# Optimization experiments

Hardware: AMD Instinct MI355X
Metric: run time of the kernel (lower is better)

Reference implementation:

```python
"""Two-layer hybrid decoder trunk (interleaved + parallel token mixers).

Layer 0 (even): pre-RMSNorm -> ONE combined input projection whose columns are
  partitioned into [q | k | v | forget-gate logits] for 8 forgetting-attention
  (FoX) heads and [B gate | C gate | x_in] for 512 short-conv channels (8 groups
  of 64); FoX heads run causal softmax attention with a cumulative log-forget-gate
  logit bias swept in 128-query blocks; the short-conv branch computes
  B * conv3(C * x_in) with a causal depthwise width-3 convolution; both outputs
  are concatenated and mapped by ONE output projection; residual add.
Layer 1 (odd): pre-RMSNorm -> multi-scale causal pooling mixer (4 channel groups,
  trailing mean over 2/4/8/16 positions minus the token itself, per-group linear
  map, per-channel scale); residual add.
Every layer: pre-RMSNorm -> squared-ReLU MLP (d_ff = 4 * D_MODEL); residual add.
Final RMSNorm.

Input  x: (BATCH, SEQ, D_MODEL) float32
Output  : (BATCH, SEQ, D_MODEL)
"""
import jax, jax.numpy as jnp
from jax import lax

D_MODEL = 1024
BATCH = 4
SEQ = 8192
DEPTH = 2

HEAD_DIM = 64
ATTN_WIDTH = D_MODEL // 2
N_HEADS_A = ATTN_WIDTH // HEAD_DIM
Q_BLOCK = 128
CONV_CH = D_MODEL // 2
CONV_K = 3
POOL_WINDOWS = (2, 4, 8, 16)
POOL_GROUPS = len(POOL_WINDOWS)
POOL_CG = D_MODEL // POOL_GROUPS
D_FF = 4 * D_MODEL
RMS_EPS = 1e-6
MIX_IN = 3 * ATTN_WIDTH + N_HEADS_A + 3 * CONV_CH
MIX_OUT = ATTN_WIDTH + CONV_CH


def rms_norm(x, g):
    xf = x.astype(jnp.float32)
    y = xf * lax.rsqrt(jnp.mean(xf * xf, axis=-1, keepdims=True) + RMS_EPS)
    return (y * g.astype(jnp.float32)).astype(x.dtype)


def forgetting_attention(q, k, v, f_logit):
    b, s, h, dh = q.shape
    nblk = s // Q_BLOCK
    log_f = jax.nn.log_sigmoid(f_logit.astype(jnp.float32))
    cum = jnp.cumsum(log_f, axis=1)
    cum_k = cum.transpose(0, 2, 1)
    q_blocks = q.reshape(b, nblk, Q_BLOCK, h, dh).transpose(1, 0, 2, 3, 4)
    cum_q_blocks = cum.reshape(b, nblk, Q_BLOCK, h).transpose(1, 0, 3, 2)
    q_pos = jnp.arange(s).reshape(nblk, Q_BLOCK)
    k_pos = jnp.arange(s)
    scale = dh ** -0.5
    neg = jnp.finfo(jnp.float32).min

    def one_block(args):
        qi, cqi, pi = args
        logits = jnp.einsum('bqhd,bkhd->bhqk', qi, k).astype(jnp.float32) * scale
        logits = logits + cqi[..., None] - cum_k[:, :, None, :]
        mask = k_pos[None, :] <= pi[:, None]
        logits = jnp.where(mask, logits, neg)
        p = jax.nn.softmax(logits, axis=-1)
        return jnp.einsum('bhqk,bkhd->bqhd', p.astype(v.dtype), v)

    out = lax.map(one_block, (q_blocks, cum_q_blocks, q_pos))
    return out.transpose(1, 0, 2, 3, 4).reshape(b, s, h * dh)


def causal_dwconv3(u, w):
    s = u.shape[1]
    up = jnp.pad(u, ((0, 0), (CONV_K - 1, 0), (0, 0)))
    return w[0] * up[:, 0:s] + w[1] * up[:, 1:s + 1] + w[2] * up[:, 2:s + 2]


def attn_conv_mixer(h, w_in, b_f, conv_w, w_out):
    b, s, _ = h.shape
    proj = h @ w_in
    a = ATTN_WIDTH
    splits = [a, 2 * a, 3 * a, 3 * a + N_HEADS_A,
              3 * a + N_HEADS_A + CONV_CH, 3 * a + N_HEADS_A + 2 * CONV_CH]
    q, k, v, f_logit, b_gate, c_gate, x_in = jnp.split(proj, splits, axis=-1)
    shp = (b, s, N_HEADS_A, HEAD_DIM)
    att = forgetting_attention(q.reshape(shp), k.reshape(shp), v.reshape(shp), f_logit + b_f)
    conv = b_gate * causal_dwconv3(c_gate * x_in, conv_w)
    return jnp.concatenate([att, conv], axis=-1) @ w_out


def causal_mean_pool_minus_self(u, window):
    s = u.shape[1]
    uf = u.astype(jnp.float32)
    cs = jnp.pad(jnp.cumsum(uf, axis=1), ((0, 0), (1, 0), (0, 0)))
    lagged = jnp.pad(cs, ((0, 0), (window - 1, 0), (0, 0)))[:, :s]
    count = jnp.minimum(jnp.arange(1, s + 1), window).astype(jnp.float32)[None, :, None]
    return ((cs[:, 1:] - lagged) / count - uf).astype(u.dtype)


def pool_mixer(h, pool_w, pool_scale):
    b, s, d = h.shape
    groups = jnp.split(h, POOL_GROUPS, axis=-1)
    pooled = jnp.stack([causal_mean_pool_minus_self(g, w) for g, w in zip(groups, POOL_WINDOWS)],
                       axis=2)
    y = jnp.einsum('bsgc,gcd->bsgd', pooled, pool_w).reshape(b, s, d)
    return y * pool_scale


def sq_relu_mlp(h, w_up, w_down):
    return jnp.square(jax.nn.relu(h @ w_up)) @ w_down


def setup_inputs(seed: int = 0) -> dict:
    key = jax.random.key(seed)
    ks = jax.random.split(key, 20)
    f32 = jnp.float32

    def nrm(k, shape, scale):
        return jax.random.normal(k, shape, f32) * scale

    def gain(k):
        return 1.0 + 0.05 * jax.random.normal(k, (D_MODEL,), f32)

    return {
        "x": jax.random.normal(ks[0], (BATCH, SEQ, D_MODEL), f32),
        "norm_mix_0": gain(ks[1]),
        "w_in_0": nrm(ks[2], (D_MODEL, MIX_IN), D_MODEL ** -0.5),
        "b_f_0": 2.0 + 0.5 * jax.random.normal(ks[3], (N_HEADS_A,), f32),
        "conv_w_0": nrm(ks[4], (CONV_K, CONV_CH), CONV_K ** -0.5),
        "w_out_0": nrm(ks[5], (MIX_OUT, D_MODEL), MIX_OUT ** -0.5),
        "norm_ffn_0": gain(ks[6]),
        "w_up_0": nrm(ks[7], (D_MODEL, D_FF), D_MODEL ** -0.5),
        "w_down_0": nrm(ks[8], (D_FF, D_MODEL), D_FF ** -0.5),
        "norm_mix_1": gain(ks[9]),
        "pool_w_1": nrm(ks[10], (POOL_GROUPS, POOL_CG, POOL_CG), POOL_CG ** -0.5),
        "pool_scale_1": 1.0 + 0.05 * jax.random.normal(ks[11], (D_MODEL,), f32),
        "norm_ffn_1": gain(ks[12]),
        "w_up_1": nrm(ks[13], (D_MODEL, D_FF), D_MODEL ** -0.5),
        "w_down_1": nrm(ks[14], (D_FF, D_MODEL), D_FF ** -0.5),
        "final_norm": gain(ks[15]),
    }


def reference(x, norm_mix_0, w_in_0, b_f_0, conv_w_0, w_out_0, norm_ffn_0, w_up_0, w_down_0,
              norm_mix_1, pool_w_1, pool_scale_1, norm_ffn_1, w_up_1, w_down_1, final_norm):
    mix_params = [(norm_mix_0, w_in_0, b_f_0, conv_w_0, w_out_0),
                  (norm_mix_1, pool_w_1, pool_scale_1)]
    ffn_params = [(norm_ffn_0, w_up_0, w_down_0), (norm_ffn_1, w_up_1, w_down_1)]
    h = x
    for i in range(DEPTH):
        mp = mix_params[i]
        if i % 2 == 0:
            h = h + attn_conv_mixer(rms_norm(h, mp[0]), *mp[1:])
        else:
            h = h + pool_mixer(rms_norm(h, mp[0]), *mp[1:])
        g, w_up, w_down = ffn_params[i]
        h = h + sq_relu_mlp(rms_norm(h, g), w_up, w_down)
    return rms_norm(h, final_norm)
```

## Files before the change

### kernel.hip

```cpp
#ifndef MK_N_LAUNCHES
#define MK_N_LAUNCHES 1
#endif
#include <hip/hip_runtime.h>
#include <hip/hip_cooperative_groups.h>
#include <cstdio>
#include <cstdint>
namespace cg = cooperative_groups;
namespace pg8 {
#define PG8_LAS __attribute__((address_space(3)))
typedef unsigned short bf16_t;
typedef short bf16x8 __attribute__((ext_vector_type(8)));
typedef float f32x4 __attribute__((ext_vector_type(4)));
typedef unsigned u32x4 __attribute__((ext_vector_type(4)));
constexpr int BM = 256, BK = 64, HALF = 128, HTB = HALF * BK * 2  , STAGE_BYTES = 8 * HTB, NXCD = 8, WGM = 8;

__host__ __device__ __forceinline__ int lds_byte(int r, int c) { const int st = (r >> 4) * 2 + (c >> 5), rr = r & 15, cc = c & 31, ob = rr * 64 + cc * 2; return st * 1024 + (ob ^ (((ob >> 9) & 1) << 5)); }
__host__ __device__ __forceinline__ void stage_rc(int b, int& R, int& C) { const int st = b / 1024, sb = b % 1024, swz = sb ^ (((sb >> 9) & 1) << 5); R = (st >> 1) * 16 + swz / 64; C = (st & 1) * 32 + (swz % 64) / 2; }
__host__ __device__ __forceinline__ int perm32(int rho) { const int n = rho >> 4, i = rho & 15; return 8 * (i >> 2) + 4 * n + (i & 3); }

struct Unit { int pm, pn; };
struct Gemm { const bf16_t* A; const bf16_t* Bt; int M, N, K; size_t a_pn_stride; };

struct StaticOrder {
    int nM, nN, nwg, G, c;
    __host__ __device__ void init(int M, int N, int G_, int c_) { nM = M / BM; nN = N / BM; nwg = nM * nN; G = G_; c = c_; }
    __host__ __device__ bool next(int i, Unit& u) const {
        const long L = (long)i * G + c; if (L >= nwg) return false;
        int wgid = (int)L; { const int q = nwg / NXCD, r = nwg % NXCD, xcd = wgid % NXCD, off = wgid / NXCD; wgid = (xcd < r ? xcd * (q + 1) : r * (q + 1) + (xcd - r) * q) + off; }
        const int nig = WGM * nN, gid = wgid / nig, fm = gid * WGM, gsz = (nM - fm) < WGM ? (nM - fm) : WGM;
        u.pm = fm + ((wgid % nig) % gsz); u.pn = (wgid % nig) / gsz; return true;
    }
    __device__ __forceinline__ void a_ready(const Unit&) const {}
    __device__ __forceinline__ void done(const Unit&) const {}
};

__device__ __forceinline__ unsigned cvt_pk_bf16(float lo, float hi) { unsigned r; asm volatile("v_cvt_pk_bf16_f32 %0, %1, %2" : "=v"(r) : "v"(lo), "v"(hi)); return r; }
typedef float f32x2 __attribute__((ext_vector_type(2)));
typedef unsigned u32x2 __attribute__((ext_vector_type(2)));
constexpr float RMS_EPS_F = 1e-6f;

struct EpiBf16 {
    static constexpr bool PERM = true, AFTER_DRAIN = false;
    bf16_t* O; int ldc; int split_cols; size_t split_stride; float scale0;
    unsigned* part;
    __device__ __forceinline__ void operator()(const f32x4 (&acc)[2][2][4][2], const Unit& u, int wr, int wc, int fr, int fq) const {
        const int row0 = u.pm * BM + wr * 64 + fr; int colt = u.pn * BM; bf16_t* base = O;
        float sc = 1.f; { const int t = colt / split_cols; base += (size_t)t * split_stride; colt -= t * split_cols; if (t == 0) sc = scale0; }
        const int col0 = colt + wc * 32 + 8 * fq;
        if (u.pn * BM < 2 * split_cols) {
            const int tq = (u.pn * BM) / split_cols;
#pragma unroll
            for (int ai = 0; ai < 2; ++ai) { float mx[2] = {0.f, 0.f};
#pragma unroll
                for (int m = 0; m < 4; ++m)
#pragma unroll
                    for (int bj = 0; bj < 2; ++bj) { const f32x4 a0 = acc[ai][bj][m][0] * sc, a1 = acc[ai][bj][m][1] * sc;
                        float p = ((a0[0] * a0[0] + a0[1] * a0[1]) + (a0[2] * a0[2] + a0[3] * a0[3])) + ((a1[0] * a1[0] + a1[1] * a1[1]) + (a1[2] * a1[2] + a1[3] * a1[3]));
                        p += __shfl_xor(p, 16); p += __shfl_xor(p, 32); mx[bj] = fmaxf(mx[bj], p); }
                const int rt = u.pm * BM + ai * HALF + wr * 64, bb = rt >> 13, tile = (rt & 8191) >> 6;
#pragma unroll
                for (int bj = 0; bj < 2; ++bj) { float x = mx[bj]; x = fmaxf(x, __shfl_xor(x, 1)); x = fmaxf(x, __shfl_xor(x, 2)); x = fmaxf(x, __shfl_xor(x, 4)); x = fmaxf(x, __shfl_xor(x, 8));
                    const int head = colt / 64 + 2 * bj + (wc >> 1);
                    if (fr == 0 && fq == 0) atomicMax(part + (((tq * 32 + bb * 8 + head) * 2 + (wc & 1)) * 128 + tile), __float_as_uint(x)); } }
        }
#pragma unroll
        for (int ai = 0; ai < 2; ++ai)
#pragma unroll
            for (int m = 0; m < 4; ++m) { bf16_t* rowp = base + (size_t)(row0 + ai * HALF + m * 16) * ldc + col0;
#pragma unroll
                for (int bj = 0; bj < 2; ++bj) { f32x4 v0 = acc[ai][bj][m][0] * sc, v1 = acc[ai][bj][m][1] * sc;
                    u32x4 w; w.x = cvt_pk_bf16(v0[0], v0[1]); w.y = cvt_pk_bf16(v0[2], v0[3]); w.z = cvt_pk_bf16(v1[0], v1[1]); w.w = cvt_pk_bf16(v1[2], v1[3]);
                    *(u32x4*)(rowp + bj * HALF) = w; } }
    }
};
struct EpiSqRelu {
    static constexpr bool PERM = true, AFTER_DRAIN = false;
    bf16_t* O; int ldc; const float* stats;
    __device__ __forceinline__ void operator()(const f32x4 (&acc)[2][2][4][2], const Unit& u, int wr, int wc, int fr, int fq) const {
        const int row0 = u.pm * BM + wr * 64 + fr; const int col0 = u.pn * BM + wc * 32 + 8 * fq;
#pragma unroll
        for (int ai = 0; ai < 2; ++ai)
#pragma unroll
            for (int m = 0; m < 4; ++m) { const int row = row0 + ai * HALF + m * 16;
                const f32x4 p = *(const f32x4*)(stats + (size_t)row * 16 + 4 * fq); float s = (p[0] + p[1]) + (p[2] + p[3]);
                s += __shfl_xor(s, 16); s += __shfl_xor(s, 32);
                const float rs = __builtin_amdgcn_rsqf(s * (1.0f / 1024.0f) + RMS_EPS_F);
                bf16_t* rowp = O + (size_t)row * ldc + col0;
#pragma unroll
                for (int bj = 0; bj < 2; ++bj) { f32x4 v0 = acc[ai][bj][m][0], v1 = acc[ai][bj][m][1];
#pragma unroll
                    for (int e = 0; e < 4; ++e) { float a = fmaxf(v0[e], 0.f) * rs, b = fmaxf(v1[e], 0.f) * rs; v0[e] = a * a; v1[e] = b * b; }
                    u32x4 w; w.x = cvt_pk_bf16(v0[0], v0[1]); w.y = cvt_pk_bf16(v0[2], v0[3]); w.z = cvt_pk_bf16(v1[0], v1[1]); w.w = cvt_pk_bf16(v1[2], v1[3]);
                    *(u32x4*)(rowp + bj * HALF) = w; } }
    }
};
template <bool WBF, bool CSC> struct EpiRes {
    static constexpr bool PERM = false, AFTER_DRAIN = false;
    const float* base; float* out; bf16_t* outb; const float* cscale; float* stats; int ldc;
    __device__ __forceinline__ void operator()(const f32x4 (&acc)[2][2][4][2], const Unit& u, int wr, int wc, int fr, int fq) const {
        const int col0 = u.pn * BM + wc * 32 + 4 * fq;
#pragma unroll
        for (int ai = 0; ai < 2; ++ai)
#pragma unroll
            for (int m = 0; m < 4; ++m) { const int r = u.pm * BM + ai * HALF + wr * 64 + m * 16 + fr; const size_t off = (size_t)r * ldc + col0; float s = 0.f;
#pragma unroll
                for (int bj = 0; bj < 2; ++bj)
#pragma unroll
                    for (int n = 0; n < 2; ++n) { const f32x4 bs = *(const f32x4*)(base + off + bj * HALF + n * 16); f32x4 v = acc[ai][bj][m][n]; if (CSC) v = v * *(const f32x4*)(cscale + col0 + bj * HALF + n * 16);
                        const f32x4 o = bs + v; *(f32x4*)(out + off + bj * HALF + n * 16) = o; s += (o[0] * o[0] + o[1] * o[1]) + (o[2] * o[2] + o[3] * o[3]);
                        if (WBF) { u32x2 w; w.x = cvt_pk_bf16(o[0], o[1]); w.y = cvt_pk_bf16(o[2], o[3]); *(u32x2*)(outb + off + bj * HALF + n * 16) = w; } }
                s += __shfl_xor(s, 16); s += __shfl_xor(s, 32);
                if (fq == 0) stats[(size_t)r * 16 + u.pn * 4 + wc] = s;
                asm volatile("" ::: "memory"); }
    }
};

template <class Epi, class Sched, bool ALIGN_EPI = false, bool SP2 = false>
__device__ __forceinline__ void gemm_phase(PG8_LAS unsigned char* lds, const Gemm g, const Sched& S, const Epi& E) {
    int tid_ = threadIdx.x; asm volatile("" : "+v"(tid_));
    const int tid = tid_, wid = __builtin_amdgcn_readfirstlane(tid >> 6), lane = tid & 63, wr = wid >> 2, wc = wid & 3, fr = lane & 15, fq = lane >> 4;
    const int K = g.K, nt = K / BK;
    unsigned voffA[2], voffB[2];
#pragma unroll
    for (int i = 0; i < 2; ++i) { int R, C; stage_rc(tid * 16 + i * 8192, R, C); const int Rb = Epi::PERM ? ((R & ~31) + perm32(R & 31)) : R;
        voffA[i] = (unsigned)(R * K + C) * 2u; voffB[i] = (unsigned)(Rb * K + C) * 2u; }
    const size_t kstep = (size_t)(BK * 2);
    const size_t hstep = (size_t)HALF * K * 2;
    const size_t tstep = 2 * hstep;
    const unsigned ldsw = (unsigned)wid * 1024u;
    const int aoff = lds_byte(wr * 64 + fr, fq * 8), boff = lds_byte(wc * 32 + fr, fq * 8);
#define PG8_SA(b, h) (((b) * 2 + (h)) * HTB)
#define PG8_SB(b, h) ((4 + (b) * 2 + (h)) * HTB)
#define PG8_STAGE(bufoff, gbase, voff) do { _Pragma("unroll") for (int _i = 0; _i < 2; ++_i) \
        __builtin_amdgcn_global_load_lds((const unsigned*)((const char*)(gbase) + (voff)[_i]), (PG8_LAS unsigned*)(lds + (bufoff) + ldsw + _i * 8192), 16, 0, 0); } while (0)
#define PG8_LDA(dst, b, h) do { _Pragma("unroll") for (int m = 0; m < 4; ++m) _Pragma("unroll") for (int k = 0; k < 2; ++k) dst[m][k] = *(const PG8_LAS bf16x8*)(lds + PG8_SA(b, h) + aoff + m * 2048 + k * 1024); } while (0)
#define PG8_LDB(dst, b, h) do { _Pragma("unroll") for (int n = 0; n < 2; ++n) _Pragma("unroll") for (int k = 0; k < 2; ++k) dst[n][k] = *(const PG8_LAS bf16x8*)(lds + PG8_SB(b, h) + boff + n * 2048 + k * 1024); } while (0)
#define PG8_MMA(ai, bj, At, Bt) do { __builtin_amdgcn_s_setprio(1); _Pragma("unroll") for (int m = 0; m < 4; ++m) _Pragma("unroll") for (int n = 0; n < 2; ++n) _Pragma("unroll") for (int k = 0; k < 2; ++k) \
        acc[ai][bj][m][n] = __builtin_amdgcn_mfma_f32_16x16x32_bf16(Bt[n][k], At[m][k], acc[ai][bj][m][n], 0, 0, 0); __builtin_amdgcn_s_setprio(0); } while (0)
#define PG8_WAIT_V(n) asm volatile("s_waitcnt vmcnt(" #n ")" ::: "memory")
#define PG8_WAIT_L(n) asm volatile("s_waitcnt lgkmcnt(" #n ")" ::: "memory")
#define PG8_BAR __builtin_amdgcn_s_barrier()
#define PG8_SCHED __builtin_amdgcn_sched_barrier(0)
    Unit cur, nxt; int ui = 0;
    if (!S.next(0, cur)) return;
    f32x4 acc[2][2][4][2];
#pragma unroll
    for (int a = 0; a < 2; ++a)
#pragma unroll
        for (int b = 0; b < 2; ++b)
#pragma unroll
            for (int m = 0; m < 4; ++m)
#pragma unroll
                for (int n = 0; n < 2; ++n) acc[a][b][m][n] = (f32x4){0.f, 0.f, 0.f, 0.f};
    bf16x8 At[4][2], B0[2][2], B1[2][2];
    const char* cA = (const char*)g.A + (size_t)cur.pm * tstep + (size_t)cur.pn * g.a_pn_stride; const char* cB = (const char*)g.Bt + (size_t)cur.pn * tstep;
    S.a_ready(cur);
    if constexpr (SP2) {
        PG8_STAGE(PG8_SB(0, 0), cB, voffB); PG8_STAGE(PG8_SB(0, 1), cB + hstep, voffB); PG8_STAGE(PG8_SA(0, 0), cA, voffA); PG8_STAGE(PG8_SA(0, 1), cA + hstep, voffA);
        if (wr == 1) PG8_BAR;
        PG8_WAIT_V(2); PG8_BAR;
        PG8_STAGE(PG8_SB(1, 0), cB + kstep, voffB); PG8_STAGE(PG8_SA(1, 0), cA + kstep, voffA); PG8_STAGE(PG8_SB(1, 1), cB + hstep + kstep, voffB);
        PG8_WAIT_V(6); PG8_BAR;
    } else {
        PG8_STAGE(PG8_SB(0, 0), cB, voffB); PG8_STAGE(PG8_SA(0, 0), cA, voffA); PG8_STAGE(PG8_SB(0, 1), cB + hstep, voffB); PG8_STAGE(PG8_SA(0, 1), cA + hstep, voffA);
        if (wr == 1) PG8_BAR;
        PG8_WAIT_V(4); PG8_BAR;
        PG8_STAGE(PG8_SB(1, 0), cB + kstep, voffB); PG8_STAGE(PG8_SA(1, 0), cA + kstep, voffA); PG8_STAGE(PG8_SB(1, 1), cB + hstep + kstep, voffB);
        PG8_WAIT_V(6); PG8_BAR;
    }
    for (;;) {
        const bool has_next = S.next(ui + 1, nxt);
        const char* nA = has_next ? (const char*)g.A + (size_t)nxt.pm * tstep + (size_t)nxt.pn * g.a_pn_stride : cA; const char* nB = has_next ? (const char*)g.Bt + (size_t)nxt.pn * tstep : cB;
        for (int t = 0; t < nt; t += 2) {
            const bool last = (t == nt - 2);
            const char* a1 = cA + (size_t)(t + 1) * kstep;
            const char* a2 = last ? nA : cA + (size_t)(t + 2) * kstep; const char* b2 = last ? nB : cB + (size_t)(t + 2) * kstep;
            const char* a3 = a2 + kstep; const char* b3 = b2 + kstep;
            if (last && has_next) S.a_ready(nxt);
            if constexpr (SP2) {
            PG8_LDB(B0, 0, 0); PG8_LDB(B1, 0, 1); PG8_SCHED; PG8_LDA(At, 0, 0); PG8_STAGE(PG8_SA(1, 1), a1 + hstep, voffA);
            PG8_WAIT_V(8); PG8_WAIT_L(0); PG8_BAR; PG8_MMA(0, 0, At, B0); PG8_MMA(0, 1, At, B1); PG8_BAR; PG8_SCHED;
            PG8_LDA(At, 0, 1); PG8_STAGE(PG8_SB(0, 0), b2, voffB); PG8_STAGE(PG8_SB(0, 1), b2 + hstep, voffB); PG8_STAGE(PG8_SA(0, 0), a2, voffA);
            PG8_WAIT_V(8); PG8_WAIT_L(0); PG8_BAR; PG8_MMA(1, 0, At, B0); PG8_MMA(1, 1, At, B1); PG8_BAR; PG8_SCHED;
            PG8_LDB(B0, 1, 0); PG8_LDB(B1, 1, 1); PG8_SCHED; PG8_LDA(At, 1, 0); PG8_STAGE(PG8_SA(0, 1), a2 + hstep, voffA);
            PG8_WAIT_V(8); PG8_WAIT_L(0); PG8_BAR; PG8_MMA(0, 0, At, B0); PG8_MMA(0, 1, At, B1); PG8_BAR; PG8_SCHED;
            PG8_LDA(At, 1, 1); PG8_STAGE(PG8_SB(1, 0), b3, voffB); PG8_STAGE(PG8_SB(1, 1), b3 + hstep, voffB); PG8_STAGE(PG8_SA(1, 0), a3, voffA);
            PG8_WAIT_V(8); PG8_WAIT_L(0); PG8_BAR; PG8_MMA(1, 0, At, B0); PG8_MMA(1, 1, At, B1); PG8_BAR; PG8_SCHED;
            } else {
            PG8_LDB(B0, 0, 0); PG8_SCHED; PG8_LDA(At, 0, 0); PG8_STAGE(PG8_SA(1, 1), a1 + hstep, voffA);
            PG8_WAIT_L(8); PG8_BAR; PG8_WAIT_L(0); PG8_MMA(0, 0, At, B0); PG8_BAR; PG8_SCHED;
            PG8_LDB(B1, 0, 1); PG8_STAGE(PG8_SB(0, 0), b2, voffB);
            PG8_BAR; PG8_WAIT_L(0); PG8_MMA(0, 1, At, B1); PG8_BAR;
            PG8_LDA(At, 0, 1); PG8_STAGE(PG8_SA(0, 0), a2, voffA);
            PG8_BAR; PG8_WAIT_L(0); PG8_MMA(1, 0, At, B0); PG8_BAR; PG8_SCHED;
            PG8_STAGE(PG8_SB(0, 1), b2 + hstep, voffB);
            PG8_WAIT_V(6); PG8_BAR; PG8_MMA(1, 1, At, B1); PG8_BAR;
            PG8_LDB(B0, 1, 0); PG8_SCHED; PG8_LDA(At, 1, 0); PG8_STAGE(PG8_SA(0, 1), a2 + hstep, voffA);
            PG8_WAIT_L(8); PG8_BAR; PG8_WAIT_L(0); PG8_MMA(0, 0, At, B0); PG8_BAR; PG8_SCHED;
            PG8_LDB(B1, 1, 1); PG8_STAGE(PG8_SB(1, 0), b3, voffB);
            PG8_BAR; PG8_WAIT_L(0); PG8_MMA(0, 1, At, B1); PG8_BAR;
            PG8_LDA(At, 1, 1); PG8_STAGE(PG8_SA(1, 0), a3, voffA);
            PG8_BAR; PG8_WAIT_L(0); PG8_MMA(1, 0, At, B0); PG8_BAR; PG8_SCHED;
            PG8_STAGE(PG8_SB(1, 1), b3 + hstep, voffB);
            PG8_WAIT_V(6); PG8_BAR; PG8_MMA(1, 1, At, B1); PG8_BAR;
            }
        }
        if constexpr (ALIGN_EPI) { if (wr == 0) PG8_BAR; }
        if constexpr (!Epi::AFTER_DRAIN) { E(acc, cur, wr, wc, fr, fq); S.done(cur); }
        if (!has_next) break;
#pragma unroll
        for (int a = 0; a < 2; ++a)
#pragma unroll
            for (int b = 0; b < 2; ++b)
#pragma unroll
                for (int m = 0; m < 4; ++m)
#pragma unroll
                    for (int n = 0; n < 2; ++n) acc[a][b][m][n] = (f32x4){0.f, 0.f, 0.f, 0.f};
        cur = nxt; cA = nA; cB = nB; ++ui;
        if constexpr (ALIGN_EPI) { if (wr == 1) PG8_BAR; }
    }
    PG8_WAIT_V(0);
    if constexpr (!ALIGN_EPI) { if (wr == 0) PG8_BAR; }
    PG8_BAR;
    if constexpr (Epi::AFTER_DRAIN) { E.fused(acc, cur, wr, wc, fr, fq, lds, wid, lane); S.done(cur); }
#undef PG8_SA
#undef PG8_SB
#undef PG8_STAGE
#undef PG8_LDA
#undef PG8_LDB
#undef PG8_MMA
#undef PG8_WAIT_V
#undef PG8_WAIT_L
#undef PG8_BAR
#undef PG8_SCHED
}
}

#ifndef PG8_SP2
#define PG8_SP2 true
#endif
#ifndef PG8_ALIGN
#define PG8_ALIGN true
#endif
#include <hip/hip_bf16.h>
#include <cmath>
namespace attn_body {
using bf16=__hip_bfloat16;
using bf16x8=__attribute__((ext_vector_type(8)))short;
using s16x4=__attribute__((ext_vector_type(4)))short;
using f32x16=__attribute__((ext_vector_type(16)))float;
using u32x4=__attribute__((ext_vector_type(4)))unsigned;
constexpr int BATCH=4,NHEAD=8,SEQ=8192,D=64,DM=NHEAD*D,OP=1024;
constexpr int NW=8,QBLK=32,QB=QBLK*NW,KVBLK=64,NQB=SEQ/QB;
constexpr int ATTN_PITCH=DM, ATTN_UNIT_ROWS=QB;
__device__ __forceinline__ int crow(int r,int hi){return (r&3)+8*(r>>2)+4*hi;}
#define SBAR() __builtin_amdgcn_sched_barrier(0)
__device__ __forceinline__ void cmask(f32x16&p0,f32x16&p1,int jb,int qrel,int hi){
  const float NEG=-INFINITY; int kb=64*jb+4*hi;
  #pragma unroll
  for(int r=0;r<16;++r){int kv=kb+(r&3)+8*(r>>2); if(kv>qrel)p0[r]=NEG; if(kv+32>qrel)p1[r]=NEG;}
}

constexpr int NSLOT=3, SLOTB=8192;
// ... 319 lines not shown
        for (unsigned j = 0; j < 16; ++j) { const unsigned c = xb_ld(&bar[XB_XCNT(j)]); sum += c; cnt += (c > 0u) ? 1u : 0u; mine = (j == x) ? c : mine; }
        if (sum == G) break;
        __builtin_amdgcn_s_sleep(1);
        if ((++sp & 255u) == 0u) { if (xb_ld(&bar[XB_TMO])) break; if (sp > XB_SPIN_CAP) { atomicAdd(&bar[XB_TMO], 1u); break; } }
    }
    nloc = mine > 0u ? mine : 1u; nx = cnt > 0u ? cnt : 1u;
}

__device__ __forceinline__ void xcd_barrier(const XcdBarrier& b) {
    asm volatile("s_waitcnt vmcnt(0)" ::: "memory");
    __syncthreads();
    if (threadIdx.x == 0) {
        unsigned* bar = b.bar;
        __builtin_amdgcn_s_waitcnt(0);
        unsigned nloc = b.st[0], nx = b.st[1];
        if (nloc == 0u) { xcd_barrier_complete(bar, b.x, nloc, nx); b.st[0] = nloc; b.st[1] = nx; }
        const unsigned old = xb_add(&bar[XB_XSUB(b.x)], 1u);
        const unsigned gen = old / nloc;
        if (old + 1u == (gen + 1u) * nloc) {
            __builtin_amdgcn_fence(__ATOMIC_RELEASE, "agent");
            asm volatile("s_waitcnt vmcnt(0)" ::: "memory");
            const unsigned og = xb_add(&bar[XB_TOP], 1u);
            const unsigned tg = og / nx;
            if (og + 1u == (tg + 1u) * nx) xb_add(&bar[XB_TOPGEN], 1u);
            else XB_SPIN(xb_ld(&bar[XB_TOPGEN]) == tg, bar);
            __builtin_amdgcn_fence(__ATOMIC_ACQUIRE, "agent");
            xb_add(&bar[XB_XGEN(b.x)], 1u);
            asm volatile("s_waitcnt vmcnt(0)" ::: "memory");
        } else {
            XB_SPIN(xb_ld(&bar[XB_XGEN(b.x)]) == gen, bar);
            __builtin_amdgcn_fence(__ATOMIC_ACQUIRE, "agent");
            asm volatile("s_waitcnt vmcnt(0)" ::: "memory");
        }
    }
    __syncthreads();
}

constexpr size_t WS_CTL = 0, WS_PART = 65536, CTL_ZERO_BYTES = 131072;
constexpr size_t WS_CTL_UNUSED_ = 0; constexpr int CW_BAR = 4096;
constexpr int MISC_OFF = RING_BYTES + 320;
struct Args { const float* in[16]; float* out; unsigned char* ws; int ph_lo, ph_hi; };
struct Frame {
    LAS unsigned char* lds;
    int tid, lane, wave, vcu, G;
};

__device__ __forceinline__ void p0_transpose_item(const float* W, int ldw, int K, int N, const float* gk, bf16* WT, int row_off, LAS float* scr, int item, int lane) {
    const int nblk = N / 32, kb = item / nblk, nb = item % nblk, k0 = 64 * kb, n0 = 32 * nb;
    { f32x4 wv[8]; const int rr = lane >> 3, cg4 = 4 * (lane & 7);
#pragma unroll
      for (int i = 0; i < 8; ++i) wv[i] = *(const GAS f32x4*)(W + (size_t)(k0 + 8 * i + rr) * ldw + n0 + cg4);
#pragma unroll
      for (int i = 0; i < 8; ++i) { const int kk = 8 * i + rr; f32x4 w = wv[i]; if (gk) w = w * gk[k0 + kk];
          scr[kk * 33 + cg4] = w.x; scr[kk * 33 + cg4 + 1] = w.y; scr[kk * 33 + cg4 + 2] = w.z; scr[kk * 33 + cg4 + 3] = w.w; } }
    LDS_WAIT(); asm volatile("" ::: "memory");
    const int c = lane & 7;
#pragma unroll
    for (int j = 0; j < 4; ++j) { const int n = (lane >> 3) + 8 * j; const LAS float* s = scr + (8 * c) * 33 + n;
        v4u o; o.x = pk2(s[0 * 33], s[1 * 33]); o.y = pk2(s[2 * 33], s[3 * 33]); o.z = pk2(s[4 * 33], s[5 * 33]); o.w = pk2(s[6 * 33], s[7 * 33]);
        *(GAS v4u*)(WT + (size_t)(row_off + n0 + n) * K + k0 + 8 * c) = o; }
    LDS_WAIT(); asm volatile("" ::: "memory");
}
__device__ __forceinline__ void p0_prologue(Frame& F, const Args& A) {
    LAS float* scr = (LAS float*)(F.lds + RING_OFF + F.wave * 16384);
    const int gw = F.vcu * NWAVES + F.wave, NGW = F.G * NWAVES;
    constexpr int I_IN = (D / 64) * (1536 / 32), I_OUT = (D / 64) * (D / 32), I_UP = (D / 64) * (FF / 32), I_DN = (FF / 64) * (D / 32), I_PL = (256 / 64) * (256 / 32);
    constexpr int NITEMS = 2 * I_IN + I_OUT + 2 * I_UP + 2 * I_DN + 4 * I_PL;
    for (int it = gw; it < NITEMS; it += NGW) {
        int r = it;
        if (r < I_IN) { p0_transpose_item(A.in[2], WIN_LD, D, 1536, nullptr, ((bf16*)(A.ws + WS_WIN)), 0, scr, r, F.lane); continue; } r -= I_IN;
        if (r < I_IN) { p0_transpose_item(A.in[2] + 1544, WIN_LD, D, 1536, nullptr, ((bf16*)(A.ws + WS_WIN)), 1536, scr, r, F.lane); continue; } r -= I_IN;
        if (r < I_OUT) { p0_transpose_item(A.in[5], D, D, D, nullptr, ((bf16*)(A.ws + WS_WOUT)), 0, scr, r, F.lane); continue; } r -= I_OUT;
        if (r < I_UP) { p0_transpose_item(A.in[7], FF, D, FF, A.in[6], ((bf16*)(A.ws + WS_WUP0)), 0, scr, r, F.lane); continue; } r -= I_UP;
        if (r < I_UP) { p0_transpose_item(A.in[13], FF, D, FF, A.in[12], ((bf16*)(A.ws + WS_WUP1)), 0, scr, r, F.lane); continue; } r -= I_UP;
        if (r < I_DN) { p0_transpose_item(A.in[8], D, FF, D, nullptr, ((bf16*)(A.ws + WS_WDN0)), 0, scr, r, F.lane); continue; } r -= I_DN;
        if (r < I_DN) { p0_transpose_item(A.in[14], D, FF, D, nullptr, ((bf16*)(A.ws + WS_WDN1)), 0, scr, r, F.lane); continue; } r -= I_DN;
        { const int gq = r / I_PL; p0_transpose_item(A.in[10] + (size_t)gq * 65536, 256, 256, 256, nullptr, ((bf16*)(A.ws + WS_POOLT)), gq * 256, scr, r % I_PL, F.lane); }
    }
    __syncthreads();
    { LAS float* wf = (LAS float*)(F.lds + RING_OFF);
      for (int idx = F.tid; idx < 8192; idx += NWAVES * 64) { const int k = idx >> 3, h = idx & 7, j = k >> 8, l = (k & 255) >> 2, e = k & 3;
          wf[((((j * 4 + e) * 2 + (h >> 2)) * 64 + l) << 2) + (h & 3)] = A.in[2][(size_t)k * WIN_LD + 1536 + h]; } }
    __syncthreads();
    { const LAS f32x4* wf4 = (const LAS f32x4*)(F.lds + RING_OFF);
      f32x4 gv[4];
#pragma unroll
      for (int j = 0; j < 4; ++j) gv[j] = *((const GAS f32x4*)A.in[1] + F.lane + 64 * j);
      const int hd = 4 * (F.lane & 1) + 2 * ((F.lane >> 1) & 1) + ((F.lane >> 2) & 1);
      const float bfh = A.in[3][hd];
      for (int m = gw; m < M; m += NGW) {
          const GAS f32x4* xr = (const GAS f32x4*)(A.in[0] + (size_t)m * D) + F.lane;
          f32x4 v[4]; float s = 0.f;
#pragma unroll
          for (int j = 0; j < 4; ++j) { v[j] = xr[64 * j]; s += (v[j].x * v[j].x + v[j].y * v[j].y) + (v[j].z * v[j].z + v[j].w * v[j].w); }
          const float rstd = 1.0f / sqrtf(wave_sum(s) * (1.f / D) + RMS_EPS);
          GAS unsigned long long* o8 = (GAS unsigned long long*)(((bf16*)(A.ws + WS_XN)) + (size_t)m * D) + F.lane;
          float a[8];
#pragma unroll
          for (int h = 0; h < 8; ++h) a[h] = 0.f;
#pragma unroll
          for (int j = 0; j < 4; ++j) { v[j] = v[j] * rstd * gv[j];
              o8[64 * j] = (unsigned long long)pk2(v[j].x, v[j].y) | ((unsigned long long)pk2(v[j].z, v[j].w) << 32);
#pragma unroll
              for (int e = 0; e < 4; ++e) { const f32x4 w0 = wf4[((j * 4 + e) * 2 + 0) * 64 + F.lane], w1 = wf4[((j * 4 + e) * 2 + 1) * 64 + F.lane]; const float xe = v[j][e];
                  a[0] += xe * w0.x; a[1] += xe * w0.y; a[2] += xe * w0.z; a[3] += xe * w0.w; a[4] += xe * w1.x; a[5] += xe * w1.y; a[6] += xe * w1.z; a[7] += xe * w1.w; } }
          float b4[4], b2[2], b1;
#pragma unroll
          for (int i = 0; i < 4; ++i) { const bool up = F.lane & 1; const float send = up ? a[i] : a[i + 4], keep = up ? a[i + 4] : a[i]; b4[i] = keep + __shfl_xor(send, 1); }
#pragma unroll
          for (int i = 0; i < 2; ++i) { const bool up = F.lane & 2; const float send = up ? b4[i] : b4[i + 2], keep = up ? b4[i + 2] : b4[i]; b2[i] = keep + __shfl_xor(send, 2); }
          { const bool up = F.lane & 4; const float send = up ? b2[0] : b2[1], keep = up ? b2[1] : b2[0]; b1 = keep + __shfl_xor(send, 4); }
          b1 += __shfl_xor(b1, 8); b1 += __shfl_xor(b1, 16); b1 += __shfl_xor(b1, 32);
          if (F.lane < 8) { const float z = b1 + bfh; const float sp = fmaxf(-z, 0.f) + log1pf(expf(-fabsf(z)));
              const int bb = m / T, tt = m % T; ((float*)(A.ws + WS_LF))[((size_t)bb * NH + hd) * T + tt] = sp * 1.4426950408889634f; }
      } }
}
__device__ __forceinline__ void conv_phase(Frame& F, const Args& A) {
    const int gw = F.vcu * NWAVES + F.wave, NGW = F.G * NWAVES;
    const bf16 *Bg = ((bf16*)(A.ws + WS_BIG)) + 3 * SPLIT, *Cg = ((bf16*)(A.ws + WS_BIG)) + 4 * SPLIT, *Xi = ((bf16*)(A.ws + WS_BIG)) + 5 * SPLIT;
    const int c0 = F.lane * 8;
    float w0[8], w1[8], w2[8];
#pragma unroll
    for (int e = 0; e < 8; ++e) { w0[e] = A.in[4][c0 + e]; w1[e] = A.in[4][CC + c0 + e]; w2[e] = A.in[4][2 * CC + c0 + e]; }
    for (int run = gw; run < M / 16; run += NGW) {
        const int m0 = run * 16, s0 = m0 % T;
        float p2[8], p1[8];
#pragma unroll
        for (int e = 0; e < 8; ++e) { p2[e] = 0.f; p1[e] = 0.f; }
        if (s0 > 0) {
            const v4u c2 = *(const GAS v4u*)(Cg + (size_t)(m0 - 2) * CC + c0), x2 = *(const GAS v4u*)(Xi + (size_t)(m0 - 2) * CC + c0);
            const v4u c1 = *(const GAS v4u*)(Cg + (size_t)(m0 - 1) * CC + c0), x1 = *(const GAS v4u*)(Xi + (size_t)(m0 - 1) * CC + c0);
#pragma unroll
            for (int q = 0; q < 4; ++q) { p2[2 * q] = __uint_as_float(c2[q] << 16) * __uint_as_float(x2[q] << 16); p2[2 * q + 1] = __uint_as_float(c2[q] & 0xffff0000u) * __uint_as_float(x2[q] & 0xffff0000u);
                                          p1[2 * q] = __uint_as_float(c1[q] << 16) * __uint_as_float(x1[q] << 16); p1[2 * q + 1] = __uint_as_float(c1[q] & 0xffff0000u) * __uint_as_float(x1[q] & 0xffff0000u); }
        }
#pragma unroll 4
        for (int i = 0; i < 16; ++i) { const size_t off = (size_t)(m0 + i) * CC + c0;
            const v4u bv = *(const GAS v4u*)(Bg + off), cv = *(const GAS v4u*)(Cg + off), xv = *(const GAS v4u*)(Xi + off);
            float y[8];
#pragma unroll
            for (int q = 0; q < 4; ++q) {
                const float cx0 = __uint_as_float(cv[q] << 16) * __uint_as_float(xv[q] << 16), cx1 = __uint_as_float(cv[q] & 0xffff0000u) * __uint_as_float(xv[q] & 0xffff0000u);
                y[2 * q] = __uint_as_float(bv[q] << 16) * (w0[2 * q] * p2[2 * q] + w1[2 * q] * p1[2 * q] + w2[2 * q] * cx0);
                y[2 * q + 1] = __uint_as_float(bv[q] & 0xffff0000u) * (w0[2 * q + 1] * p2[2 * q + 1] + w1[2 * q + 1] * p1[2 * q + 1] + w2[2 * q + 1] * cx1);
                p2[2 * q] = p1[2 * q]; p2[2 * q + 1] = p1[2 * q + 1]; p1[2 * q] = cx0; p1[2 * q + 1] = cx1; }
            v4u o; o.x = pk2(y[0], y[1]); o.y = pk2(y[2], y[3]); o.z = pk2(y[4], y[5]); o.w = pk2(y[6], y[7]);
            *(GAS v4u*)(((bf16*)(A.ws + WS_A2)) + (size_t)(m0 + i) * D + AW + c0) = o; }
    }
}
template <int W> __device__ __forceinline__ void pool_run(Frame& F, const Args& A, int grp, int m0) {
    const int c = grp * 256 + F.lane * 4; const f32x4 gv = *(const GAS f32x4*)(A.in[9] + c);
    const int s0 = m0 % T; const int lane = F.lane;
    bf16* P = ((bf16*)(A.ws + WS_BIG)) + (size_t)grp * M * 256 + lane * 4;
    const float* H = A.out; const float* stats = (const float*)(A.ws + WS_STATS);
    f32x4 hist[W]; f32x4 ws = (f32x4){0.f, 0.f, 0.f, 0.f};
#define POOL_LD8(v, mb) do { const f32x2s sp_ = *(const GAS f32x2s*)(stats + (size_t)((mb) + (lane >> 3)) * 16 + 2 * (lane & 7)); \
        _Pragma("unroll") for (int j_ = 0; j_ < 8; ++j_) v[j_] = *(const GAS f32x4*)(H + (size_t)((mb) + j_) * D + c); \
        float p_ = sp_.x + sp_.y; p_ += __shfl_xor(p_, 1); p_ += __shfl_xor(p_, 2); p_ += __shfl_xor(p_, 4); const float r_ = 1.0f / sqrtf(p_ * (1.f / D) + RMS_EPS); \
        _Pragma("unroll") for (int j_ = 0; j_ < 8; ++j_) v[j_] = v[j_] * (__shfl(r_, 8 * j_) * gv); } while (0)
    typedef float f32x2s __attribute__((ext_vector_type(2)));
    if (s0 > 0) {
        if (W > 8) { f32x4 v[8]; POOL_LD8(v, m0 - 16);
#pragma unroll
            for (int j = 0; j < 8; ++j) { if (16 - j <= W - 1) { hist[(W - 1 - (16 - j)) & (W - 1)] = v[j]; ws += v[j]; } } }
        { f32x4 v[8]; POOL_LD8(v, m0 - 8);
#pragma unroll
            for (int j = 0; j < 8; ++j) { if (8 - j <= W - 1) { hist[(W - 1 - (8 - j)) & (W - 1)] = v[j]; ws += v[j]; } } }
        hist[W - 1] = (f32x4){0.f, 0.f, 0.f, 0.f};
    } else {
#pragma unroll
        for (int i = 0; i < W; ++i) hist[i] = (f32x4){0.f, 0.f, 0.f, 0.f};
    }
    for (int t = 0; t < 32; t += 16) {
#pragma unroll
        for (int hf = 0; hf < 2; ++hf) { f32x4 v[8]; POOL_LD8(v, m0 + t + 8 * hf);
#pragma unroll
            for (int j = 0; j < 8; ++j) { const int i = 8 * hf + j; const int idx = (W - 1 + i) % W; const int m = m0 + t + i;
                ws += v[j] - hist[idx]; hist[idx] = v[j];
                const int cnt = (s0 + t + i + 1 < W) ? (s0 + t + i + 1) : W; const f32x4 o = ws * (1.0f / (float)cnt) - v[j];
                v2u w; w.x = pk2(o.x, o.y); w.y = pk2(o.z, o.w); *(GAS v2u*)(P + (size_t)m * 256) = w; } }
    }
#undef POOL_LD8
}
__device__ __forceinline__ void pool_phase(Frame& F, const Args& A) {
    const int gw = F.vcu * NWAVES + F.wave, NGW = F.G * NWAVES;
    for (int task = gw; task < 4 * (M / 32); task += NGW) {
        const int run = task >> 2, grp = ((task & 3) + (task >> 11)) & 3, m0 = run * 32;
        if (grp == 0) pool_run<2>(F, A, 0, m0); else if (grp == 1) pool_run<4>(F, A, 1, m0); else if (grp == 2) pool_run<8>(F, A, 2, m0); else pool_run<16>(F, A, 3, m0);
    }
}
__device__ __forceinline__ void final_phase(Frame& F, const Args& A) {
    const int gw = F.vcu * NWAVES + F.wave, NGW = F.G * NWAVES;
    f32x4 gv[4];
#pragma unroll
    for (int j = 0; j < 4; ++j) gv[j] = *((const GAS f32x4*)A.in[15] + F.lane + 64 * j);
    for (int m = gw; m < M; m += NGW) {
        GAS f32x4* xr = (GAS f32x4*)(A.out + (size_t)m * D) + F.lane;
        f32x4 v[4]; float s = 0.f;
#pragma unroll
        for (int j = 0; j < 4; ++j) { v[j] = xr[64 * j]; s += (v[j].x * v[j].x + v[j].y * v[j].y) + (v[j].z * v[j].z + v[j].w * v[j].w); }
        const float rstd = 1.0f / sqrtf(wave_sum(s) * (1.f / D) + RMS_EPS);
#pragma unroll
        for (int j = 0; j < 4; ++j) xr[64 * j] = v[j] * rstd * gv[j];
    }
}

__global__ void __launch_bounds__(NWAVES * 64, 2) skel_fwd(Args args) {
    extern __shared__ __attribute__((aligned(16))) unsigned char lds[];
    for (int u = threadIdx.x; u < (LDS_BYTES - RING_BYTES) / 4; u += NWAVES * 64) ((LAS unsigned*)((LAS unsigned char*)lds + RING_BYTES))[u] = 0u;
    __syncthreads();
    const XcdBarrier bar = xcd_barrier_post((unsigned*)(args.ws + WS_CTL) + CW_BAR, (volatile LAS unsigned*)((LAS unsigned char*)lds + MISC_OFF) + 8);
    Frame F;
#define MKFRAME() do { int t_ = threadIdx.x; asm volatile("" : "+v"(t_)); F.lds = (LAS unsigned char*)lds; F.tid = t_; F.lane = t_ & 63; F.wave = __builtin_amdgcn_readfirstlane(t_ >> 6); \
        F.G = gridDim.x; { const int bx = blockIdx.x; F.vcu = (F.G % 8 == 0) ? (bx % 8) * (F.G / 8) + bx / 8 : bx; } } while (0)
    const Args& A = args;
    const int lo = args.ph_lo, hi = args.ph_hi;
#ifndef PHM
#define PHM 0x7ff
#endif
#define IN(k) (((PHM >> (k)) & 1) && lo <= (k) && (k) < hi)
#define SEAM(k) do { if (IN(k) && IN((k) + 1)) xcd_barrier(bar); } while (0)
#ifndef DUP
#define DUP 0
#endif
#ifndef XSYNC
#define XSYNC 0
#endif
#define REP(k) for (int rep_ = 0; rep_ < 1 + ((DUP >> (k)) & 1); ++rep_)
#define LDSP ((LAS unsigned char*)lds + RING_OFF)
#define FFN_UP(k, WUP) do { if (IN(k)) { pg8::Gemm g{((bf16*)(A.ws + WS_XN)), ((bf16*)(A.ws + WUP)), M, FF, D, 0}; pg8::StaticOrder S; S.init(M, FF, (int)gridDim.x, (int)blockIdx.x); \
        pg8::EpiSqRelu E{((bf16*)(A.ws + WS_BIG)), FF, ((float*)(A.ws + WS_STATS))}; \
        pg8::gemm_phase<pg8::EpiSqRelu, pg8::StaticOrder, true, true>(LDSP, g, S, E); } } while (0)
#define FFN_DN(k, WDN) do { if (IN(k)) { pg8::Gemm g{((bf16*)(A.ws + WS_BIG)), ((bf16*)(A.ws + WDN)), M, D, FF, 0}; pg8::StaticOrder S; S.init(M, D, (int)gridDim.x, (int)blockIdx.x); \
        pg8::EpiRes<false, false> E{A.out, A.out, nullptr, nullptr, ((float*)(A.ws + WS_STATS)), D}; \
        pg8::gemm_phase<pg8::EpiRes<false, false>, pg8::StaticOrder, true, true>(LDSP, g, S, E); } } while (0)

    REP(0) if (IN(0)) { MKFRAME(); p0_prologue(F, A); __syncthreads(); }
    for (int xs_ = 0; xs_ < XSYNC; ++xs_) xcd_barrier(bar);
    SEAM(0);
    REP(1) if (IN(1)) { pg8::Gemm g{((bf16*)(A.ws + WS_XN)), ((bf16*)(A.ws + WS_WIN)), M, NIN, D, 0}; pg8::StaticOrder S; S.init(M, NIN, (int)gridDim.x, (int)blockIdx.x);
        pg8::EpiBf16 E{((bf16*)(A.ws + WS_BIG)), 512, 512, SPLIT, attn_body::C2, (unsigned*)(A.ws + WS_PART)};
        pg8::gemm_phase<pg8::EpiBf16, pg8::StaticOrder, true, true>(LDSP, g, S, E); }
    SEAM(1);
    if (IN(2)) { const attn_body::bf16* qkv = (const attn_body::bf16*)(A.ws + WS_BIG);
        const attn_body::AttnTensors AT{qkv, qkv + SPLIT, qkv + 2 * SPLIT, (attn_body::bf16*)(A.ws + WS_A2), (const float*)(A.ws + WS_LF), (const float*)(A.ws + WS_PART)};
        const attn_body::StaticOrder S((int)gridDim.x, (int)blockIdx.x);
        REP(2) attn_body::attn_phase<attn_body::StaticOrder>((char*)lds + RING_OFF, AT, S);
        REP(11) { MKFRAME(); conv_phase(F, A); } }
    SEAM(2);
    REP(3) if (IN(3)) { pg8::Gemm g{((bf16*)(A.ws + WS_A2)), ((bf16*)(A.ws + WS_WOUT)), M, D, D, 0}; pg8::StaticOrder S; S.init(M, D, (int)gridDim.x, (int)blockIdx.x);
        pg8::EpiRes<true, false> E{A.in[0], A.out, ((bf16*)(A.ws + WS_XN)), nullptr, ((float*)(A.ws + WS_STATS)), D};
        pg8::gemm_phase<pg8::EpiRes<true, false>, pg8::StaticOrder, true, true>(LDSP, g, S, E); }
    SEAM(3);
    REP(4) FFN_UP(4, WS_WUP0); SEAM(4);
    FFN_DN(5, WS_WDN0); SEAM(5);
    REP(6) if (IN(6)) { MKFRAME(); pool_phase(F, A); }
    SEAM(6);
    if (IN(7)) { pg8::Gemm g{((bf16*)(A.ws + WS_BIG)), ((bf16*)(A.ws + WS_POOLT)), M, D, 256, (size_t)M * 256 * 2}; pg8::StaticOrder S; S.init(M, D, (int)gridDim.x, (int)blockIdx.x);
        pg8::EpiRes<true, true> E{A.out, A.out, ((bf16*)(A.ws + WS_XN)), A.in[11], ((float*)(A.ws + WS_STATS)), D};
        pg8::gemm_phase<pg8::EpiRes<true, true>, pg8::StaticOrder, true, true>(LDSP, g, S, E); }
    SEAM(7);
    FFN_UP(8, WS_WUP1); SEAM(8);
    FFN_DN(9, WS_WDN1); SEAM(9);
    if (IN(10)) { MKFRAME(); final_phase(F, A); }
#undef IN
#undef SEAM
}

extern "C" void kernel_launch(void* const* d_in, const int* in_sizes, int n_in, void* d_out, int out_size, void* d_ws, size_t ws_size, hipStream_t stream) {
    static int grid = 0;
    if (grid == 0) {
        if (n_in != 16 || in_sizes[0] != M * D || out_size != M * D || ws_size < WS_END) { fprintf(stderr, "kernel_launch: unexpected shapes (n_in %d, in0 %d, out %d, ws %zu); nothing launched\n", n_in, n_in > 0 ? in_sizes[0] : -1, out_size, ws_size); grid = -1; return; }
        int dev = 0, cus = 0, per_cu = 0;
        if (hipGetDevice(&dev) != hipSuccess || hipDeviceGetAttribute(&cus, hipDeviceAttributeMultiprocessorCount, dev) != hipSuccess) { grid = -1; return; }
        if (hipFuncSetAttribute((const void*)skel_fwd, hipFuncAttributeMaxDynamicSharedMemorySize, LDS_BYTES) != hipSuccess) { fprintf(stderr, "kernel_launch: hipFuncSetAttribute failed\n"); grid = -1; return; }
        if (hipOccupancyMaxActiveBlocksPerMultiprocessor(&per_cu, (const void*)skel_fwd, NWAVES * 64, LDS_BYTES) != hipSuccess || per_cu < 1) { fprintf(stderr, "kernel_launch: occupancy query says %d\n", per_cu); per_cu = 1; }
        (void)hipGetLastError();
        grid = cus * 1;
    }
    if (grid < 0) return;
    if (hipMemsetAsync((char*)d_ws + WS_CTL, 0, CTL_ZERO_BYTES, stream) != hipSuccess) { fprintf(stderr, "kernel_launch: memset failed\n"); return; }
    Args a{};
    for (int i = 0; i < 16; ++i) a.in[i] = (const float*)d_in[i];
    a.out = (float*)d_out; a.ws = (unsigned char*)d_ws;
#if MK_N_LAUNCHES == 1
    a.ph_lo = 0; a.ph_hi = 11;
    void* kargs[] = {&a};
    hipError_t e = hipLaunchCooperativeKernel((const void*)skel_fwd, dim3(grid), dim3(NWAVES * 64), kargs, LDS_BYTES, stream);
    if (e != hipSuccess) fprintf(stderr, "kernel_launch: cooperative launch failed: %s (grid %d)\n", hipGetErrorString(e), grid);
#else
    for (int p = 0; p < 11; ++p) { a.ph_lo = p; a.ph_hi = p + 1; hipLaunchKernelGGL(skel_fwd, dim3(grid), dim3(NWAVES * 64), LDS_BYTES, stream, a); }
#endif
}
```

Before: 1.686 ms.

## Keep residual stream in bf16 workspace instead of fp32 output buffer

The residual-add epilogue is rewritten so the running hidden state is stored only as bf16 in the XN workspace, not as fp32 plus a bf16 copy. Intermediate residual GEMMs read a bf16 base and write bf16 in place, and only the last down-projection writes fp32 to the output. The pool phase now reads the bf16 hidden state. The epilogue also switches to the permuted column layout, giving 8-wide contiguous stores. This cuts global memory traffic per residual epilogue, but rounding the residual to bf16 at every step loses precision.

```diff
diff --git a/kernel.hip b/kernel.hip
--- a/kernel.hip
+++ b/kernel.hip
@@ -94,21 +94,27 @@
                     *(u32x4*)(rowp + bj * HALF) = w; } }
     }
 };
-template <bool WBF, bool CSC> struct EpiRes {
-    static constexpr bool PERM = false, AFTER_DRAIN = false;
-    const float* base; float* out; bf16_t* outb; const float* cscale; float* stats; int ldc;
+template <bool BASEBF, bool OUTF32, bool CSC> struct EpiRes {
+    static constexpr bool PERM = true, AFTER_DRAIN = false;
+    const void* base; void* out; const float* cscale; float* stats; int ldc;
     __device__ __forceinline__ void operator()(const f32x4 (&acc)[2][2][4][2], const Unit& u, int wr, int wc, int fr, int fq) const {
-        const int col0 = u.pn * BM + wc * 32 + 4 * fq;
+        const int row0 = u.pm * BM + wr * 64 + fr, col0 = u.pn * BM + wc * 32 + 8 * fq;
 #pragma unroll
         for (int ai = 0; ai < 2; ++ai)
 #pragma unroll
-            for (int m = 0; m < 4; ++m) { const int r = u.pm * BM + ai * HALF + wr * 64 + m * 16 + fr; const size_t off = (size_t)r * ldc + col0; float s = 0.f;
-#pragma unroll
-                for (int bj = 0; bj < 2; ++bj)
-#pragma unroll
-                    for (int n = 0; n < 2; ++n) { const f32x4 bs = *(const f32x4*)(base + off + bj * HALF + n * 16); f32x4 v = acc[ai][bj][m][n]; if (CSC) v = v * *(const f32x4*)(cscale + col0 + bj * HALF + n * 16);
-                        const f32x4 o = bs + v; *(f32x4*)(out + off + bj * HALF + n * 16) = o; s += (o[0] * o[0] + o[1] * o[1]) + (o[2] * o[2] + o[3] * o[3]);
-                        if (WBF) { u32x2 w; w.x = cvt_pk_bf16(o[0], o[1]); w.y = cvt_pk_bf16(o[2], o[3]); *(u32x2*)(outb + off + bj * HALF + n * 16) = w; } }
+            for (int m = 0; m < 4; ++m) { const int r = row0 + ai * HALF + m * 16; float s = 0.f;
+#pragma unroll
+                for (int bj = 0; bj < 2; ++bj) { const size_t off = (size_t)r * ldc + col0 + bj * HALF; f32x4 b0, b1;
+                    if (BASEBF) { const u32x4 w = *(const u32x4*)((const bf16_t*)base + off);
+                        b0 = (f32x4){__uint_as_float(w.x << 16), __uint_as_float(w.x & 0xffff0000u), __uint_as_float(w.y << 16), __uint_as_float(w.y & 0xffff0000u)};
+                        b1 = (f32x4){__uint_as_float(w.z << 16), __uint_as_float(w.z & 0xffff0000u), __uint_as_float(w.w << 16), __uint_as_float(w.w & 0xffff0000u)}; }
+                    else { b0 = *(const f32x4*)((const float*)base + off); b1 = *(const f32x4*)((const float*)base + off + 4); }
+                    f32x4 v0 = acc[ai][bj][m][0], v1 = acc[ai][bj][m][1];
+                    if (CSC) { v0 = v0 * *(const f32x4*)(cscale + col0 + bj * HALF); v1 = v1 * *(const f32x4*)(cscale + col0 + bj * HALF + 4); }
+                    const f32x4 o0 = b0 + v0, o1 = b1 + v1;
+                    s += ((o0[0] * o0[0] + o0[1] * o0[1]) + (o0[2] * o0[2] + o0[3] * o0[3])) + ((o1[0] * o1[0] + o1[1] * o1[1]) + (o1[2] * o1[2] + o1[3] * o1[3]));
+                    if (OUTF32) { *(f32x4*)((float*)out + off) = o0; *(f32x4*)((float*)out + off + 4) = o1; }
+                    else { u32x4 w; w.x = cvt_pk_bf16(o0[0], o0[1]); w.y = cvt_pk_bf16(o0[2], o0[3]); w.z = cvt_pk_bf16(o1[0], o1[1]); w.w = cvt_pk_bf16(o1[2], o1[3]); *(u32x4*)((bf16_t*)out + off) = w; } }
                 s += __shfl_xor(s, 16); s += __shfl_xor(s, 32);
                 if (fq == 0) stats[(size_t)r * 16 + u.pn * 4 + wc] = s;
                 asm volatile("" ::: "memory"); }
@@ -734,10 +740,10 @@
     const int c = grp * 256 + F.lane * 4; const f32x4 gv = *(const GAS f32x4*)(A.in[9] + c);
     const int s0 = m0 % T; const int lane = F.lane;
     bf16* P = ((bf16*)(A.ws + WS_BIG)) + (size_t)grp * M * 256 + lane * 4;
-    const float* H = A.out; const float* stats = (const float*)(A.ws + WS_STATS);
+    const bf16* H = (const bf16*)(A.ws + WS_XN); const float* stats = (const float*)(A.ws + WS_STATS);
     f32x4 hist[W]; f32x4 ws = (f32x4){0.f, 0.f, 0.f, 0.f};
 #define POOL_LD8(v, mb) do { const f32x2s sp_ = *(const GAS f32x2s*)(stats + (size_t)((mb) + (lane >> 3)) * 16 + 2 * (lane & 7)); \
-        _Pragma("unroll") for (int j_ = 0; j_ < 8; ++j_) v[j_] = *(const GAS f32x4*)(H + (size_t)((mb) + j_) * D + c); \
+        _Pragma("unroll") for (int j_ = 0; j_ < 8; ++j_) { const v2u hw_ = *(const GAS v2u*)(H + (size_t)((mb) + j_) * D + c); v[j_] = (f32x4){__uint_as_float(hw_.x << 16), __uint_as_float(hw_.x & 0xffff0000u), __uint_as_float(hw_.y << 16), __uint_as_float(hw_.y & 0xffff0000u)}; } \
         float p_ = sp_.x + sp_.y; p_ += __shfl_xor(p_, 1); p_ += __shfl_xor(p_, 2); p_ += __shfl_xor(p_, 4); const float r_ = 1.0f / sqrtf(p_ * (1.f / D) + RMS_EPS); \
         _Pragma("unroll") for (int j_ = 0; j_ < 8; ++j_) v[j_] = v[j_] * (__shfl(r_, 8 * j_) * gv); } while (0)
     typedef float f32x2s __attribute__((ext_vector_type(2)));
@@ -813,9 +819,9 @@
 #define FFN_UP(k, WUP) do { if (IN(k)) { pg8::Gemm g{((bf16*)(A.ws + WS_XN)), ((bf16*)(A.ws + WUP)), M, FF, D, 0}; pg8::StaticOrder S; S.init(M, FF, (int)gridDim.x, (int)blockIdx.x); \
         pg8::EpiSqRelu E{((bf16*)(A.ws + WS_BIG)), FF, ((float*)(A.ws + WS_STATS))}; \
         pg8::gemm_phase<pg8::EpiSqRelu, pg8::StaticOrder, true, true>(LDSP, g, S, E); } } while (0)
-#define FFN_DN(k, WDN) do { if (IN(k)) { pg8::Gemm g{((bf16*)(A.ws + WS_BIG)), ((bf16*)(A.ws + WDN)), M, D, FF, 0}; pg8::StaticOrder S; S.init(M, D, (int)gridDim.x, (int)blockIdx.x); \
-        pg8::EpiRes<false, false> E{A.out, A.out, nullptr, nullptr, ((float*)(A.ws + WS_STATS)), D}; \
-        pg8::gemm_phase<pg8::EpiRes<false, false>, pg8::StaticOrder, true, true>(LDSP, g, S, E); } } while (0)
+#define FFN_DN(k, WDN, LASTF) do { if (IN(k)) { pg8::Gemm g{((bf16*)(A.ws + WS_BIG)), ((bf16*)(A.ws + WDN)), M, D, FF, 0}; pg8::StaticOrder S; S.init(M, D, (int)gridDim.x, (int)blockIdx.x); \
+        if (LASTF) { pg8::EpiRes<true, true, false> E{(const void*)(A.ws + WS_XN), (void*)A.out, nullptr, ((float*)(A.ws + WS_STATS)), D}; pg8::gemm_phase<pg8::EpiRes<true, true, false>, pg8::StaticOrder, true, true>(LDSP, g, S, E); } \
+        else { pg8::EpiRes<true, false, false> E{(const void*)(A.ws + WS_XN), (void*)(A.ws + WS_XN), nullptr, ((float*)(A.ws + WS_STATS)), D}; pg8::gemm_phase<pg8::EpiRes<true, false, false>, pg8::StaticOrder, true, true>(LDSP, g, S, E); } } } while (0)
 
     REP(0) if (IN(0)) { MKFRAME(); p0_prologue(F, A); __syncthreads(); }
     for (int xs_ = 0; xs_ < XSYNC; ++xs_) xcd_barrier(bar);
@@ -831,19 +837,19 @@
         REP(11) { MKFRAME(); conv_phase(F, A); } }
     SEAM(2);
     REP(3) if (IN(3)) { pg8::Gemm g{((bf16*)(A.ws + WS_A2)), ((bf16*)(A.ws + WS_WOUT)), M, D, D, 0}; pg8::StaticOrder S; S.init(M, D, (int)gridDim.x, (int)blockIdx.x);
-        pg8::EpiRes<true, false> E{A.in[0], A.out, ((bf16*)(A.ws + WS_XN)), nullptr, ((float*)(A.ws + WS_STATS)), D};
-        pg8::gemm_phase<pg8::EpiRes<true, false>, pg8::StaticOrder, true, true>(LDSP, g, S, E); }
+        pg8::EpiRes<false, false, false> E{(const void*)A.in[0], (void*)(A.ws + WS_XN), nullptr, ((float*)(A.ws + WS_STATS)), D};
+        pg8::gemm_phase<pg8::EpiRes<false, false, false>, pg8::StaticOrder, true, true>(LDSP, g, S, E); }
     SEAM(3);
     REP(4) FFN_UP(4, WS_WUP0); SEAM(4);
-    FFN_DN(5, WS_WDN0); SEAM(5);
+    FFN_DN(5, WS_WDN0, false); SEAM(5);
     REP(6) if (IN(6)) { MKFRAME(); pool_phase(F, A); }
     SEAM(6);
     if (IN(7)) { pg8::Gemm g{((bf16*)(A.ws + WS_BIG)), ((bf16*)(A.ws + WS_POOLT)), M, D, 256, (size_t)M * 256 * 2}; pg8::StaticOrder S; S.init(M, D, (int)gridDim.x, (int)blockIdx.x);
-        pg8::EpiRes<true, true> E{A.out, A.out, ((bf16*)(A.ws + WS_XN)), A.in[11], ((float*)(A.ws + WS_STATS)), D};
-        pg8::gemm_phase<pg8::EpiRes<true, true>, pg8::StaticOrder, true, true>(LDSP, g, S, E); }
+        pg8::EpiRes<true, false, true> E{(const void*)(A.ws + WS_XN), (void*)(A.ws + WS_XN), A.in[11], ((float*)(A.ws + WS_STATS)), D};
+        pg8::gemm_phase<pg8::EpiRes<true, false, true>, pg8::StaticOrder, true, true>(LDSP, g, S, E); }
     SEAM(7);
     FFN_UP(8, WS_WUP1); SEAM(8);
-    FFN_DN(9, WS_WDN1); SEAM(9);
+    FFN_DN(9, WS_WDN1, true); SEAM(9);
     if (IN(10)) { MKFRAME(); final_phase(F, A); }
 #undef IN
 #undef SEAM
```

Measured after the change: 1.562 ms. 1.08x faster.
